# Optimization experiments

Hardware: AMD Instinct MI355X
Metric: run time of the kernel (lower is better)

Reference implementation:

```python
"""One inference step of a 2-layer hybrid streaming encoder trunk (Hymba-style parallel head groups).

Each layer: x += W_out[ retention_group(n) || shortconv_group(n) ] with n = RMSNorm(x), where both
head groups read slices of ONE combined input projection of n; then x += SqReLU-MLP(RMSNorm(x)).
A final RMSNorm is applied. Retention is multi-scale per-head exponential decay (RetNet), computed in
its chunkwise-recurrent form (chunks of CHUNK frames, scan over chunks) with rotary q/k and a
per-head group norm + swish output gate. The short-conv group computes B * conv3(C * h) with a causal
depthwise width-3 convolution.

Inputs:
  x_prompt   (BATCH, SEQ, D_MODEL)            first SEQ frames of BATCH new streams, positions 0..SEQ-1
  x_sample   (DEC_BATCH, DEC_SEQ, D_MODEL)     next frames of running streams, positions PAST_LEN..PAST_LEN+DEC_SEQ-1
  state_ret  (DEPTH, DEC_BATCH, N_RET_HEADS, RET_HEAD_DIM, RET_HEAD_DIM)  retention state after PAST_LEN frames
  state_conv (DEPTH, DEC_BATCH, CONV_K-1, CONV_WIDTH)   last 2 conv-input rows (C*h) of the past
  weights (stacked over DEPTH where per-layer).
Returns tuple:
  (y_prompt         (BATCH, SEQ, D_MODEL),
   y_sample         (DEC_BATCH, DEC_SEQ, D_MODEL),
   new_ret_prompt   (DEPTH, BATCH, N_RET_HEADS, RET_HEAD_DIM, RET_HEAD_DIM),
   new_conv_prompt  (DEPTH, BATCH, CONV_K-1, CONV_WIDTH),
   new_ret_sample   (DEPTH, DEC_BATCH, N_RET_HEADS, RET_HEAD_DIM, RET_HEAD_DIM),
   new_conv_sample  (DEPTH, DEC_BATCH, CONV_K-1, CONV_WIDTH))
"""
import jax, jax.numpy as jnp
from jax import lax

D_MODEL = 1024
BATCH = 8
SEQ = 4096
DEPTH = 2
DEC_BATCH = 16
DEC_SEQ = 16
PAST_LEN = 2048

CHUNK = 64
MIX_WIDTH = D_MODEL
RET_WIDTH = MIX_WIDTH // 2
CONV_WIDTH = MIX_WIDTH - RET_WIDTH
N_RET_HEADS = 4
RET_HEAD_DIM = RET_WIDTH // N_RET_HEADS
CONV_K = 3
D_FF = 4 * D_MODEL
ROPE_BASE = 10000.0
RMS_EPS = 1e-6
GN_EPS = 1e-5
IN_COLS = 4 * RET_WIDTH + 3 * CONV_WIDTH
SPLITS = [RET_WIDTH, 2 * RET_WIDTH, 3 * RET_WIDTH, 4 * RET_WIDTH,
          4 * RET_WIDTH + CONV_WIDTH, 4 * RET_WIDTH + 2 * CONV_WIDTH]


def rms_norm(x, w):
    xf = x.astype(jnp.float32)
    y = xf * lax.rsqrt(jnp.mean(xf * xf, axis=-1, keepdims=True) + RMS_EPS)
    return (y * w.astype(jnp.float32)).astype(x.dtype)


def retention_log_decay():
    return jnp.log(1.0 - jnp.exp2(-5.0 - jnp.arange(N_RET_HEADS, dtype=jnp.float32)))


def rope(x, pos):
    half = RET_HEAD_DIM // 2
    inv = ROPE_BASE ** (-jnp.arange(half, dtype=jnp.float32) / half)
    ang = pos.astype(jnp.float32)[:, None] * inv[None, :]
    cos = jnp.cos(ang)[None, :, None, :]
    sin = jnp.sin(ang)[None, :, None, :]
    x1, x2 = x[..., :half], x[..., half:]
    return jnp.concatenate([x1 * cos - x2 * sin, x1 * sin + x2 * cos], axis=-1)


def retention_chunkwise(q, k, v, r0, chunk):
    """o_n = sum_{m<=n} gamma^(n-m) (q_n . k_m) v_m, via chunkwise recurrence.
    q, k, v (B, L, H, d) float32; r0 (B, H, d, d). Returns o (B, L, H, d), final state."""
    b, l, h, d = q.shape
    nc = l // chunk

    def to_chunks(t):
        return t.reshape(b, nc, chunk, h, d).transpose(1, 0, 3, 2, 4)

    lg = retention_log_decay()
    idx = jnp.arange(chunk, dtype=jnp.float32)
    diff = idx[:, None] - idx[None, :]
    causal = diff >= 0
    dmat = jnp.where(causal[None], jnp.exp(jnp.where(causal, diff, 0.0)[None] * lg[:, None, None]), 0.0)
    q_dec = jnp.exp((idx[None, :] + 1.0) * lg[:, None])
    k_dec = jnp.exp((chunk - 1.0 - idx[None, :]) * lg[:, None])
    chunk_dec = jnp.exp(chunk * lg)

    def step(r, qkv):
        qc, kc, vc = qkv
        s = jnp.einsum('bhnd,bhmd->bhnm', qc, kc) * dmat[None]
        o = (jnp.einsum('bhnm,bhmv->bhnv', s, vc)
             + jnp.einsum('bhnd,bhdv->bhnv', qc * q_dec[None, :, :, None], r))
        r = (r * chunk_dec[None, :, None, None]
             + jnp.einsum('bhmd,bhmv->bhdv', kc * k_dec[None, :, :, None], vc))
        return r, o

    r_final, o = lax.scan(step, r0, (to_chunks(q), to_chunks(k), to_chunks(v)))
    o = o.transpose(1, 0, 3, 2, 4).reshape(b, l, h, d)
    return o, r_final


def hybrid_layer(x, pos, r0, conv_buf, chunk, ln1_w, w_in, conv_w, ret_norm_w, w_out,
                 ln2_w, w_up, w_down):
    b, l, _ = x.shape
    n = rms_norm(x, ln1_w)
    proj = n @ w_in
    q, k, v, g, gate_b, gate_c, hc = jnp.split(proj, SPLITS, axis=-1)

    shp = (b, l, N_RET_HEADS, RET_HEAD_DIM)
    qf = rope(q.reshape(shp).astype(jnp.float32), pos)
    kf = rope(k.reshape(shp).astype(jnp.float32), pos) * (RET_HEAD_DIM ** -0.5)
    vf = v.reshape(shp).astype(jnp.float32)
    o, r_new = retention_chunkwise(qf, kf, vf, r0.astype(jnp.float32), chunk)
    mu = jnp.mean(o, axis=-1, keepdims=True)
    oc = o - mu
    o = oc * lax.rsqrt(jnp.mean(oc * oc, axis=-1, keepdims=True) + GN_EPS)
    o = o.reshape(b, l, RET_WIDTH) * ret_norm_w.astype(jnp.float32)
    ret_out = (jax.nn.silu(g.astype(jnp.float32)) * o).astype(x.dtype)

    u = gate_c * hc
    padded = jnp.concatenate([conv_buf.astype(u.dtype), u], axis=1)
    z = padded[:, 0:l] * conv_w[:, 0]
    for j in range(1, CONV_K):
        z = z + padded[:, j:j + l] * conv_w[:, j]
    conv_out = gate_b * z
    new_buf = padded[:, l:]

    x = x + jnp.concatenate([ret_out, conv_out], axis=-1) @ w_out

    h2 = rms_norm(x, ln2_w)
    x = x + jnp.square(jax.nn.relu(h2 @ w_up)) @ w_down
    return x, r_new, new_buf


def setup_inputs(seed: int = 0) -> dict:
    key = jax.random.key(seed)
    ks = jax.random.split(key, 13)
    f32 = jnp.float32
    nrm = jax.random.normal
    return {
        "x_prompt": nrm(ks[0], (BATCH, SEQ, D_MODEL), f32),
        "x_sample": nrm(ks[1], (DEC_BATCH, DEC_SEQ, D_MODEL), f32),
        "state_ret": 0.1 * nrm(ks[2], (DEPTH, DEC_BATCH, N_RET_HEADS, RET_HEAD_DIM, RET_HEAD_DIM), f32),
        "state_conv": nrm(ks[3], (DEPTH, DEC_BATCH, CONV_K - 1, CONV_WIDTH), f32),
        "ln1_w": 1.0 + 0.02 * nrm(ks[4], (DEPTH, D_MODEL), f32),
        "w_in": nrm(ks[5], (DEPTH, D_MODEL, IN_COLS), f32) * D_MODEL ** -0.5,
        "conv_w": nrm(ks[6], (DEPTH, CONV_WIDTH, CONV_K), f32) * CONV_K ** -0.5,
        "ret_norm_w": 1.0 + 0.02 * nrm(ks[7], (DEPTH, RET_WIDTH), f32),
        "w_out": nrm(ks[8], (DEPTH, MIX_WIDTH, D_MODEL), f32) * MIX_WIDTH ** -0.5,
        "ln2_w": 1.0 + 0.02 * nrm(ks[9], (DEPTH, D_MODEL), f32),
        "w_mlp_up": nrm(ks[10], (DEPTH, D_MODEL, D_FF), f32) * D_MODEL ** -0.5,
        "w_mlp_down": nrm(ks[11], (DEPTH, D_FF, D_MODEL), f32) * D_FF ** -0.5,
        "ln_f_w": 1.0 + 0.02 * nrm(ks[12], (D_MODEL,), f32),
    }


def reference(x_prompt, x_sample, state_ret, state_conv, ln1_w, w_in, conv_w, ret_norm_w,
              w_out, ln2_w, w_mlp_up, w_mlp_down, ln_f_w):
    b_p, l_p, _ = x_prompt.shape
    b_s, l_s, _ = x_sample.shape
    pos_p = jnp.arange(l_p)
    pos_s = PAST_LEN + jnp.arange(l_s)
    chunk_p = min(CHUNK, l_p)
    chunk_s = l_s

    xp, xs = x_prompt, x_sample
    ret_p, conv_p, ret_s, conv_s = [], [], [], []
    for i in range(DEPTH):
        r0_p = jnp.zeros((b_p, N_RET_HEADS, RET_HEAD_DIM, RET_HEAD_DIM), jnp.float32)
        buf0_p = jnp.zeros((b_p, CONV_K - 1, CONV_WIDTH), x_prompt.dtype)
        xp, rp, bp = hybrid_layer(xp, pos_p, r0_p, buf0_p, chunk_p, ln1_w[i], w_in[i], conv_w[i],
                                  ret_norm_w[i], w_out[i], ln2_w[i], w_mlp_up[i], w_mlp_down[i])
        xs, rs, bs = hybrid_layer(xs, pos_s, state_ret[i], state_conv[i], chunk_s, ln1_w[i], w_in[i],
                                  conv_w[i], ret_norm_w[i], w_out[i], ln2_w[i], w_mlp_up[i],
                                  w_mlp_down[i])
        ret_p.append(rp)
        conv_p.append(bp)
        ret_s.append(rs)
        conv_s.append(bs)

    y_prompt = rms_norm(xp, ln_f_w)
    y_sample = rms_norm(xs, ln_f_w)
    new_ret_prompt = jnp.stack(ret_p).astype(state_ret.dtype)
    new_conv_prompt = jnp.stack(conv_p).astype(state_conv.dtype)
    new_ret_sample = jnp.stack(ret_s).astype(state_ret.dtype)
    new_conv_sample = jnp.stack(conv_s).astype(state_conv.dtype)
    return (y_prompt, y_sample, new_ret_prompt, new_conv_prompt, new_ret_sample, new_conv_sample)
```

## Files before the change

### kernel.hip

```cpp
#include <hip/hip_runtime.h>
#include <hip/hip_cooperative_groups.h>
#include <cstdio>
#include <cstdint>
namespace cg = cooperative_groups;
namespace pg8 {
#define PG8_LAS __attribute__((address_space(3)))
typedef unsigned short bf16_t;
typedef short bf16x8 __attribute__((ext_vector_type(8)));
typedef float f32x4 __attribute__((ext_vector_type(4)));
typedef unsigned u32x4 __attribute__((ext_vector_type(4)));
constexpr int BM = 256, BK = 64, HALF = 128, HTB = HALF * BK * 2  , STAGE_BYTES = 8 * HTB, NXCD = 8, WGM = 8;

__host__ __device__ __forceinline__ int lds_byte(int r, int c) { const int st = (r >> 4) * 2 + (c >> 5), rr = r & 15, cc = c & 31, ob = rr * 64 + cc * 2; return st * 1024 + (ob ^ (((ob >> 9) & 1) << 5)); }
__host__ __device__ __forceinline__ void stage_rc(int b, int& R, int& C) { const int st = b / 1024, sb = b % 1024, swz = sb ^ (((sb >> 9) & 1) << 5); R = (st >> 1) * 16 + swz / 64; C = (st & 1) * 32 + (swz % 64) / 2; }
__host__ __device__ __forceinline__ int perm32(int rho) { const int n = rho >> 4, i = rho & 15; return 8 * (i >> 2) + 4 * n + (i & 3); }

struct Unit { int pm, pn; };
struct Gemm { const bf16_t* A; const bf16_t* Bt; int M, N, K; };

struct StaticOrder {
    int nM, nN, nwg, G, c;
    __host__ __device__ void init(int M, int N, int G_, int c_) { nM = M / BM; nN = N / BM; nwg = nM * nN; G = G_; c = c_; }
    __host__ __device__ bool next(int i, Unit& u) const {
        const long L = (long)i * G + c; if (L >= nwg) return false;
        int wgid = (int)L; { const int q = nwg / NXCD, r = nwg % NXCD, xcd = wgid % NXCD, off = wgid / NXCD; wgid = (xcd < r ? xcd * (q + 1) : r * (q + 1) + (xcd - r) * q) + off; }
        const int nig = WGM * nN, gid = wgid / nig, fm = gid * WGM, gsz = (nM - fm) < WGM ? (nM - fm) : WGM;
        u.pm = fm + ((wgid % nig) % gsz); u.pn = (wgid % nig) / gsz; return true;
    }
    __device__ __forceinline__ void a_ready(const Unit&) const {}
    __device__ __forceinline__ void done(const Unit&) const {}
};

__device__ __forceinline__ unsigned cvt_pk_bf16(float lo, float hi) { unsigned r; asm volatile("v_cvt_pk_bf16_f32 %0, %1, %2" : "=v"(r) : "v"(lo), "v"(hi)); return r; }
typedef float f32x2 __attribute__((ext_vector_type(2)));

constexpr int DM = 1024, NBATCH = 8, SEQ = 4096, DEPTH = 2, DBATCH = 16, DSEQ = 16, PAST = 2048;
constexpr int MP = NBATCH * SEQ, MS = DBATCH * DSEQ, MT = MP + MS;
constexpr int NIN = 3584, DFF = 4096, LDP = 3072;
constexpr float RMS_EPS = 1e-6f, GN_EPS = 1e-5f;

__device__ __forceinline__ void store8bf(bf16_t* p, const f32x4 a, const f32x4 b) {
    u32x4 w; w.x = cvt_pk_bf16(a[0], a[1]); w.y = cvt_pk_bf16(a[2], a[3]); w.z = cvt_pk_bf16(b[0], b[1]); w.w = cvt_pk_bf16(b[2], b[3]);
    *(u32x4*)p = w;
}
__device__ __forceinline__ float row_rstd(const float* ssp, int r) {
    const f32x4* sp = (const f32x4*)(ssp + (size_t)r * 16);
    const f32x4 s0 = sp[0], s1 = sp[1], s2 = sp[2], s3 = sp[3];
    const f32x4 s = (s0 + s1) + (s2 + s3);
    const float tot = (s[0] + s[1]) + (s[2] + s[3]);
    return __builtin_amdgcn_rsqf(tot * (1.0f / DM) + RMS_EPS);
}
__device__ __forceinline__ float silu_f(float x) { return x * __builtin_amdgcn_rcpf(1.0f + __builtin_amdgcn_exp2f(-1.4426950408889634f * x)); }

struct EpiIn {
    static constexpr bool PERM = true, AFTER_DRAIN = false;
    bf16_t* proj; const float* ssp; const float* rcos; const float* rsin; float* nconv_p; float* nconv_s;
    __device__ __forceinline__ void operator()(const f32x4 (&acc)[2][2][4][2], const Unit& u, int wr, int wc, int fr, int fq) const {
        const int pn = u.pn, tcol = wc * 32 + 8 * fq;
#pragma unroll
        for (int ai = 0; ai < 2; ++ai)
#pragma unroll
            for (int m = 0; m < 4; ++m) {
                const int r = u.pm * BM + ai * HALF + wr * 64 + m * 16 + fr;
                const float rs = row_rstd(ssp, r);
                const f32x4 a0 = acc[ai][0][m][0] * rs, a1 = acc[ai][0][m][1] * rs, b0 = acc[ai][1][m][0] * rs, b1 = acc[ai][1][m][1] * rs;
                bf16_t* prow = proj + (size_t)r * LDP;
                if (pn < 4) {
                    const int pos = r < MP ? (r & (SEQ - 1)) : PAST + (r & (DSEQ - 1));
                    const int i0 = 32 * (wc & 1) + 8 * fq;
                    const f32x4 c0 = *(const f32x4*)(rcos + pos * 64 + i0), c1 = *(const f32x4*)(rcos + pos * 64 + i0 + 4);
                    const f32x4 s0 = *(const f32x4*)(rsin + pos * 64 + i0), s1 = *(const f32x4*)(rsin + pos * 64 + i0 + 4);
                    const f32x4 o10 = a0 * c0 - b0 * s0, o11 = a1 * c1 - b1 * s1, o20 = a0 * s0 + b0 * c0, o21 = a1 * s1 + b1 * c1;
                    const int dcol = (pn < 2 ? 0 : 512) + 128 * (2 * (pn & 1) + (wc >> 1)) + i0;
                    store8bf(prow + dcol, o10, o11); store8bf(prow + dcol + 64, o20, o21);
                } else if (pn < 10) {
                    f32x4 x0 = a0, x1 = a1, y0 = b0, y1 = b1;
                    if (pn == 6 || pn == 7) {
#pragma unroll
                        for (int e = 0; e < 4; ++e) { x0[e] = silu_f(x0[e]); x1[e] = silu_f(x1[e]); y0[e] = silu_f(y0[e]); y1[e] = silu_f(y1[e]); }
                    }
                    const int dcol = 256 * pn + tcol;
                    store8bf(prow + dcol, x0, x1); store8bf(prow + dcol + 128, y0, y1);
                } else {
                    const f32x4 u0 = a0 * b0, u1 = a1 * b1;
                    const int cc = 128 * (pn - 10) + tcol;
                    store8bf(prow + 2560 + cc, u0, u1);
                    if (r < MP) { const int t = r & (SEQ - 1); if (t >= SEQ - 2) { float* d = nconv_p + (size_t)((r >> 12) * 2 + (t - (SEQ - 2))) * 512 + cc; *(f32x4*)d = u0; *(f32x4*)(d + 4) = u1; } }
                    else { const int t = r & (DSEQ - 1); if (t >= DSEQ - 2) { float* d = nconv_s + (size_t)(((r - MP) >> 4) * 2 + (t - (DSEQ - 2))) * 512 + cc; *(f32x4*)d = u0; *(f32x4*)(d + 4) = u1; } }
                }
            }
    }
};
struct EpiRes {
    static constexpr bool PERM = false, AFTER_DRAIN = false;
    const float* xs_main; const float* xs_tail; float* X; bf16_t* xb; float* ssp;
    __device__ __forceinline__ void operator()(const f32x4 (&acc)[2][2][4][2], const Unit& u, int wr, int wc, int fr, int fq) const {
        typedef unsigned u32x2v __attribute__((ext_vector_type(2)));
#pragma unroll
        for (int ai = 0; ai < 2; ++ai)
#pragma unroll
            for (int m = 0; m < 4; ++m) {
                const int r = u.pm * BM + ai * HALF + wr * 64 + m * 16 + fr;
                const float* xs = r < MP ? xs_main + (size_t)r * DM : xs_tail + (size_t)(r - MP) * DM;
                float ss = 0.f;
#pragma unroll
                for (int bj = 0; bj < 2; ++bj)
#pragma unroll
                    for (int n = 0; n < 2; ++n) {
                        const int c = u.pn * BM + bj * HALF + wc * 32 + n * 16 + 4 * fq;
                        const f32x4 v = *(const f32x4*)(xs + c) + acc[ai][bj][m][n];
                        *(f32x4*)(X + (size_t)r * DM + c) = v;
                        u32x2v w; w.x = cvt_pk_bf16(v[0], v[1]); w.y = cvt_pk_bf16(v[2], v[3]);
                        *(u32x2v*)(xb + (size_t)r * DM + c) = w;
                        ss += (v[0] * v[0] + v[1] * v[1]) + (v[2] * v[2] + v[3] * v[3]);
                    }
                ss += __shfl_xor(ss, 16); ss += __shfl_xor(ss, 32);
                if (fq == 0) ssp[(size_t)r * 16 + 4 * u.pn + wc] = ss;
            }
    }
};
struct EpiUp {
    static constexpr bool PERM = true, AFTER_DRAIN = false;
    bf16_t* H; const float* ssp;
    __device__ __forceinline__ void operator()(const f32x4 (&acc)[2][2][4][2], const Unit& u, int wr, int wc, int fr, int fq) const {
#pragma unroll
        for (int ai = 0; ai < 2; ++ai)
#pragma unroll
            for (int m = 0; m < 4; ++m) {
                const int r = u.pm * BM + ai * HALF + wr * 64 + m * 16 + fr;
                const float rs = row_rstd(ssp, r);
                bf16_t* hrow = H + (size_t)r * DFF + u.pn * BM + wc * 32 + 8 * fq;
#pragma unroll
                for (int bj = 0; bj < 2; ++bj) {
                    f32x4 v0 = acc[ai][bj][m][0] * rs, v1 = acc[ai][bj][m][1] * rs;
#pragma unroll
                    for (int e = 0; e < 4; ++e) { const float p = fmaxf(v0[e], 0.f), q = fmaxf(v1[e], 0.f); v0[e] = p * p; v1[e] = q * q; }
                    store8bf(hrow + bj * HALF, v0, v1);
                }
            }
    }
};
template <class Epi, class Sched, bool ALIGN_EPI = false, bool SP2 = false>
__device__ __forceinline__ void gemm_phase(PG8_LAS unsigned char* lds, const Gemm g, const Sched& S, const Epi& E) {
    int tid_o = threadIdx.x; asm volatile("" : "+v"(tid_o));
    const int tid = tid_o, wid = __builtin_amdgcn_readfirstlane(tid >> 6), lane = tid & 63, wr = wid >> 2, wc = wid & 3, fr = lane & 15, fq = lane >> 4;
    const int K = g.K, nt = K / BK;
    unsigned voffA[2], voffB[2];
#pragma unroll
    for (int i = 0; i < 2; ++i) { int R, C; stage_rc(tid * 16 + i * 8192, R, C); const int Rb = Epi::PERM ? ((R & ~31) + perm32(R & 31)) : R;
        voffA[i] = (unsigned)(R * K + C) * 2u; voffB[i] = (unsigned)(Rb * K + C) * 2u; }
    const size_t kstep = (size_t)(BK * 2);
    const size_t hstep = (size_t)HALF * K * 2;
    const size_t tstep = 2 * hstep;
    const unsigned ldsw = (unsigned)wid * 1024u;
    const int aoff = lds_byte(wr * 64 + fr, fq * 8), boff = lds_byte(wc * 32 + fr, fq * 8);
#define PG8_SA(b, h) (((b) * 2 + (h)) * HTB)
#define PG8_SB(b, h) ((4 + (b) * 2 + (h)) * HTB)
#define PG8_STAGE(bufoff, gbase, voff) do { _Pragma("unroll") for (int _i = 0; _i < 2; ++_i) \
        __builtin_amdgcn_global_load_lds((const unsigned*)((const char*)(gbase) + (voff)[_i]), (PG8_LAS unsigned*)(lds + (bufoff) + ldsw + _i * 8192), 16, 0, 0); } while (0)
#define PG8_LDA(dst, b, h) do { _Pragma("unroll") for (int m = 0; m < 4; ++m) _Pragma("unroll") for (int k = 0; k < 2; ++k) dst[m][k] = *(const PG8_LAS bf16x8*)(lds + PG8_SA(b, h) + aoff + m * 2048 + k * 1024); } while (0)
#define PG8_LDB(dst, b, h) do { _Pragma("unroll") for (int n = 0; n < 2; ++n) _Pragma("unroll") for (int k = 0; k < 2; ++k) dst[n][k] = *(const PG8_LAS bf16x8*)(lds + PG8_SB(b, h) + boff + n * 2048 + k * 1024); } while (0)
#define PG8_MMA(ai, bj, At, Bt) do { __builtin_amdgcn_s_setprio(1); _Pragma("unroll") for (int m = 0; m < 4; ++m) _Pragma("unroll") for (int n = 0; n < 2; ++n) _Pragma("unroll") for (int k = 0; k < 2; ++k) \
        acc[ai][bj][m][n] = __builtin_amdgcn_mfma_f32_16x16x32_bf16(Bt[n][k], At[m][k], acc[ai][bj][m][n], 0, 0, 0); __builtin_amdgcn_s_setprio(0); } while (0)
#define PG8_WAIT_V(n) asm volatile("s_waitcnt vmcnt(" #n ")" ::: "memory")
#define PG8_WAIT_L(n) asm volatile("s_waitcnt lgkmcnt(" #n ")" ::: "memory")
#define PG8_BAR __builtin_amdgcn_s_barrier()
#define PG8_SCHED __builtin_amdgcn_sched_barrier(0)
    Unit cur, nxt; int ui = 0;
    if (!S.next(0, cur)) return;
    f32x4 acc[2][2][4][2];
#pragma unroll
    for (int a = 0; a < 2; ++a)
#pragma unroll
        for (int b = 0; b < 2; ++b)
#pragma unroll
            for (int m = 0; m < 4; ++m)
#pragma unroll
                for (int n = 0; n < 2; ++n) acc[a][b][m][n] = (f32x4){0.f, 0.f, 0.f, 0.f};
    bf16x8 At[4][2], B0[2][2], B1[2][2];
    const char* cA = (const char*)g.A + (size_t)cur.pm * tstep; const char* cB = (const char*)g.Bt + (size_t)cur.pn * tstep;
    S.a_ready(cur);
    if constexpr (SP2) {
        PG8_STAGE(PG8_SB(0, 0), cB, voffB); PG8_STAGE(PG8_SB(0, 1), cB + hstep, voffB); PG8_STAGE(PG8_SA(0, 0), cA, voffA); PG8_STAGE(PG8_SA(0, 1), cA + hstep, voffA);
        if (wr == 1) PG8_BAR;
        PG8_WAIT_V(2); PG8_BAR;
        PG8_STAGE(PG8_SB(1, 0), cB + kstep, voffB); PG8_STAGE(PG8_SA(1, 0), cA + kstep, voffA); PG8_STAGE(PG8_SB(1, 1), cB + hstep + kstep, voffB);
        PG8_WAIT_V(6); PG8_BAR;
    } else {
        PG8_STAGE(PG8_SB(0, 0), cB, voffB); PG8_STAGE(PG8_SA(0, 0), cA, voffA); PG8_STAGE(PG8_SB(0, 1), cB + hstep, voffB); PG8_STAGE(PG8_SA(0, 1), cA + hstep, voffA);
        if (wr == 1) PG8_BAR;
        PG8_WAIT_V(4); PG8_BAR;
        PG8_STAGE(PG8_SB(1, 0), cB + kstep, voffB); PG8_STAGE(PG8_SA(1, 0), cA + kstep, voffA); PG8_STAGE(PG8_SB(1, 1), cB + hstep + kstep, voffB);
        PG8_WAIT_V(6); PG8_BAR;
    }
    for (;;) {
        const bool has_next = S.next(ui + 1, nxt);
        const char* nA = has_next ? (const char*)g.A + (size_t)nxt.pm * tstep : cA; const char* nB = has_next ? (const char*)g.Bt + (size_t)nxt.pn * tstep : cB;
        for (int t = 0; t < nt; t += 2) {
            const bool last = (t == nt - 2);
// ... 94 lines not shown
        for (unsigned j = 0; j < 16; ++j) { const unsigned c = xb_ld(&bar[XB_XCNT(j)]); sum += c; cnt += (c > 0u) ? 1u : 0u; mine = (j == x) ? c : mine; }
        if (sum == G) break;
        __builtin_amdgcn_s_sleep(1);
        if ((++sp & 255u) == 0u) { if (xb_ld(&bar[XB_TMO])) break; if (sp > XB_SPIN_CAP) { atomicAdd(&bar[XB_TMO], 1u); break; } }
    }
    nloc = mine > 0u ? mine : 1u; nx = cnt > 0u ? cnt : 1u;
}

__device__ __forceinline__ void xcd_barrier(const XcdBarrier& b) {
    asm volatile("s_waitcnt vmcnt(0)" ::: "memory");
    __syncthreads();
    if (threadIdx.x == 0) {
        unsigned* bar = b.bar;
        __builtin_amdgcn_s_waitcnt(0);
        unsigned nloc = b.st[0], nx = b.st[1];
        if (nloc == 0u) { xcd_barrier_complete(bar, b.x, nloc, nx); b.st[0] = nloc; b.st[1] = nx; }
        const unsigned old = xb_add(&bar[XB_XSUB(b.x)], 1u);
        const unsigned gen = old / nloc;
        if (old + 1u == (gen + 1u) * nloc) {
            __builtin_amdgcn_fence(__ATOMIC_RELEASE, "agent");
            asm volatile("s_waitcnt vmcnt(0)" ::: "memory");
            const unsigned og = xb_add(&bar[XB_TOP], 1u);
            const unsigned tg = og / nx;
            if (og + 1u == (tg + 1u) * nx) xb_add(&bar[XB_TOPGEN], 1u);
            else XB_SPIN(xb_ld(&bar[XB_TOPGEN]) == tg, bar);
            __builtin_amdgcn_fence(__ATOMIC_ACQUIRE, "agent");
            xb_add(&bar[XB_XGEN(b.x)], 1u);
            asm volatile("s_waitcnt vmcnt(0)" ::: "memory");
        } else {
            XB_SPIN(xb_ld(&bar[XB_XGEN(b.x)]) == gen, bar);
            __builtin_amdgcn_fence(__ATOMIC_ACQUIRE, "agent");
            asm volatile("s_waitcnt vmcnt(0)" ::: "memory");
        }
    }
    __syncthreads();
}

using pg8::bf16_t; using pg8::bf16x8; using pg8::f32x4; using pg8::u32x4;
using pg8::DM; using pg8::MP; using pg8::MS; using pg8::MT; using pg8::NIN; using pg8::DFF; using pg8::LDP; using pg8::SEQ; using pg8::DSEQ;
using pg8::NBATCH; using pg8::DBATCH; using pg8::DEPTH;
#define LAS __attribute__((address_space(3)))
typedef unsigned u32x2 __attribute__((ext_vector_type(2)));
typedef float f32x2 __attribute__((ext_vector_type(2)));

constexpr int NTHR = 512;
constexpr int LDS_BYTES = 147456;
constexpr size_t O_YP = 0, O_YS = (size_t)MP * DM, O_RETP = O_YS + (size_t)MS * DM, O_CONVP = O_RETP + (size_t)DEPTH * NBATCH * 4 * 16384,
                 O_RETS = O_CONVP + (size_t)DEPTH * NBATCH * 2 * 512, O_CONVS = O_RETS + (size_t)DEPTH * DBATCH * 4 * 16384;
constexpr size_t MiB = 1u << 20;
constexpr size_t WS_WIN = 0, WS_WOUT = 14 * MiB, WS_WUP = 18 * MiB, WS_WDN = 34 * MiB;
constexpr size_t WS_COS = 50 * MiB, WS_SIN = 51 * MiB, WS_SSP = 52 * MiB, WS_SSEG = 55 * MiB;
constexpr size_t WS_CTL = 54 * MiB + 512 * 1024;
constexpr int CTL_WORDS = 8192, CW_CNT = 4096;
constexpr size_t WS_XB = 71 * MiB;
constexpr size_t WS_PROJ = 136 * MiB;
constexpr size_t WS_MIX = WS_PROJ + (size_t)MT * LDP * 2;
constexpr size_t WS_H = WS_PROJ;
constexpr size_t WS_END = WS_MIX + (size_t)MT * DM * 2;
static_assert(WS_XB + (size_t)MT * DM * 2 <= WS_PROJ && WS_END <= 512 * MiB && WS_H + (size_t)MT * DFF * 2 <= WS_END, "ws map");

__device__ __forceinline__ float bf2f(unsigned b) { return __uint_as_float(b << 16); }
__device__ __forceinline__ unsigned pk2(float lo, float hi) { return pg8::cvt_pk_bf16(lo, hi); }
__device__ __forceinline__ float ex2(float x) { return __builtin_amdgcn_exp2f(x); }
__device__ __forceinline__ f32x4 mma(const bf16x8 x, const bf16x8 y, const f32x4 c) { return __builtin_amdgcn_mfma_f32_16x16x32_bf16(x, y, c, 0, 0, 0); }
__device__ __forceinline__ bf16x8 frag(LAS unsigned char* base, int row, int stride, int kg, int kb) { return *(const LAS bf16x8*)(base + row * stride + 16 * kg + 64 * kb); }

constexpr int R_Q = 0, R_K = 17408, R_KT = 34816, R_VT = 53248, R_SP = 71680, R_RT = 80896, R_ST = 115712;
constexpr int SQ = 272, ST = 144;
__device__ __forceinline__ void ret_item(LAS unsigned char* lds, const bf16_t* proj, bf16_t* mix, int row0, int nchunks, int CL, int h, float lg2, bool full,
                                         int rinit, const float* rsrc, int nprefix, float* rdst, const float* gnw) {
    int tid_o = threadIdx.x; asm volatile("" : "+v"(tid_o));
    const int tid = tid_o, w = __builtin_amdgcn_readfirstlane(tid >> 6), lane = tid & 63, j = lane & 15, ig = lane >> 4;
    f32x4 R[8];
#pragma unroll
    for (int dt = 0; dt < 8; ++dt) {
#pragma unroll
        for (int t = 0; t < 4; ++t) {
            const int idx = (16 * dt + 4 * ig + t) * 128 + 16 * w + j;
            float v = 0.f;
            if (rinit == 2) v = rsrc[idx];
            else if (rinit == 1) { for (int s = 0; s < nprefix; ++s) v += rsrc[(size_t)s * 16384 + idx] * ex2(lg2 * 512.f * (float)(nprefix - 1 - s)); }
            R[dt][t] = v;
        }
    }
    if (full) {
#pragma unroll
        for (int dt = 0; dt < 8; ++dt) { u32x2 p; p.x = pk2(R[dt][0], R[dt][1]); p.y = pk2(R[dt][2], R[dt][3]); *(LAS u32x2*)(lds + R_RT + (16 * w + j) * SQ + (16 * dt + 4 * ig) * 2) = p; }
    }
    const float cdec = ex2(lg2 * (float)CL);
    const float kdec = ex2(lg2 * (float)(CL - 1 - lane));
    u32x4 qreg[2], kreg[2], vreg[2];
    const u32x4 zero4 = (u32x4){0u, 0u, 0u, 0u};
#define RET_LOAD(c) do { _Pragma("unroll") for (int it = 0; it < 2; ++it) { \
        const int qm = (tid + NTHR * it) >> 4, qd = (tid + NTHR * it) & 15, kd = w + 8 * it; \
        const bf16_t* rb = proj + (size_t)(row0 + (c) * 64) * LDP + h * 128; \
        qreg[it] = (full && qm < CL) ? *(const u32x4*)(rb + (size_t)qm * LDP + 8 * qd) : zero4; \
        kreg[it] = (lane < CL) ? *(const u32x4*)(rb + (size_t)lane * LDP + 512 + 8 * kd) : zero4; \
        vreg[it] = (lane < CL) ? *(const u32x4*)(rb + (size_t)lane * LDP + 1024 + 8 * kd) : zero4; } } while (0)
    RET_LOAD(0);
    for (int c = 0; c < nchunks; ++c) {
#pragma unroll
        for (int it = 0; it < 2; ++it) {
            const int qm = (tid + NTHR * it) >> 4, qd = (tid + NTHR * it) & 15, kd = w + 8 * it;
            if (full) { *(LAS u32x4*)(lds + R_Q + qm * SQ + 16 * qd) = qreg[it]; *(LAS u32x4*)(lds + R_K + lane * SQ + 16 * kd) = kreg[it]; }
#pragma unroll
            for (int e = 0; e < 4; ++e) {
                const unsigned kw = kreg[it][e], vw = vreg[it][e];
                const unsigned kp = pk2(bf2f(kw & 0xffffu) * kdec, bf2f(kw >> 16) * kdec);
                *(LAS unsigned short*)(lds + R_KT + (8 * kd + 2 * e) * ST + 2 * lane) = (unsigned short)(kp & 0xffffu);
                *(LAS unsigned short*)(lds + R_KT + (8 * kd + 2 * e + 1) * ST + 2 * lane) = (unsigned short)(kp >> 16);
                *(LAS unsigned short*)(lds + R_VT + (8 * kd + 2 * e) * ST + 2 * lane) = (unsigned short)(vw & 0xffffu);
                *(LAS unsigned short*)(lds + R_VT + (8 * kd + 2 * e + 1) * ST + 2 * lane) = (unsigned short)(vw >> 16);
// ... 118 lines not shown
#pragma unroll
            for (int e = 0; e < 4; ++e) {
                const float u0 = bf2f(uu[e] & 0xffffu), u1 = bf2f(uu[e] >> 16), b0 = bf2f(bb[e] & 0xffffu), b1 = bf2f(bb[e] >> 16);
                res[2 * e] = b0 * (w0[2 * e] * um2[2 * e] + w1[2 * e] * um1[2 * e] + w2[2 * e] * u0);
                res[2 * e + 1] = b1 * (w0[2 * e + 1] * um2[2 * e + 1] + w1[2 * e + 1] * um1[2 * e + 1] + w2[2 * e + 1] * u1);
                um2[2 * e] = um1[2 * e]; um1[2 * e] = u0; um2[2 * e + 1] = um1[2 * e + 1]; um1[2 * e + 1] = u1;
            }
            u32x4 o; o.x = pk2(res[0], res[1]); o.y = pk2(res[2], res[3]); o.z = pk2(res[4], res[5]); o.w = pk2(res[6], res[7]);
            *(u32x4*)(mix + row * DM + 512 + c0) = o;
        }
    }
}

__device__ __forceinline__ void conv_weight(const float* W, int K, int N, bf16_t* Wt, const float* ksc, int mode, int gtid, int nthr) {
    const int nitems = (K / 8) * N;
    for (int it = gtid; it < nitems; it += nthr) {
        const int ko = it / N, np = it - ko * N, k0 = ko * 8;
        int col = np; float cs = 1.f;
        if (mode == 1) {
            const int pn = np >> 8, bj = (np >> 7) & 1, t = np & 127;
            if (pn < 4) { col = (pn < 2 ? 0 : 512) + 128 * (2 * (pn & 1) + (t >> 6)) + 64 * bj + (t & 63); if (pn >= 2) cs = 0.08838834764831845f; }
            else if (pn >= 10) col = (bj ? 3072 : 2560) + 128 * (pn - 10) + t;
        }
        float v[8];
#pragma unroll
        for (int e = 0; e < 8; ++e) v[e] = W[(size_t)(k0 + e) * N + col] * (ksc ? ksc[k0 + e] : 1.f) * cs;
        u32x4 o; o.x = pk2(v[0], v[1]); o.y = pk2(v[2], v[3]); o.z = pk2(v[4], v[5]); o.w = pk2(v[6], v[7]);
        *(u32x4*)(Wt + (size_t)np * K + k0) = o;
    }
}
__device__ __forceinline__ float wave_sum(float v) {
#pragma unroll
    for (int o = 1; o < 64; o <<= 1) v += __shfl_xor(v, o);
    return v;
}

struct Args { const float* in[13]; float* out; unsigned char* ws; };

__global__ void __launch_bounds__(NTHR, 2) hymba_fwd(Args args) {
    extern __shared__ __attribute__((aligned(16))) unsigned char lds_raw[];
    LAS unsigned char* lds = (LAS unsigned char*)lds_raw;
    cg::grid_group grid = cg::this_grid();
    const int tid = threadIdx.x, lane = tid & 63, wave = __builtin_amdgcn_readfirstlane(tid >> 6);
    const int G = gridDim.x, bx = blockIdx.x;
    const int gtid = bx * NTHR + tid, nthr = G * NTHR, gw = bx * 8 + wave, ngw = G * 8;
    unsigned char* ws = args.ws;
    const float* x_prompt = args.in[0]; const float* x_sample = args.in[1]; const float* state_ret = args.in[2]; const float* state_conv = args.in[3];
    const float* ln1_w = args.in[4]; const float* w_in = args.in[5]; const float* conv_w = args.in[6]; const float* ret_norm_w = args.in[7];
    const float* w_out = args.in[8]; const float* ln2_w = args.in[9]; const float* w_up = args.in[10]; const float* w_dn = args.in[11]; const float* ln_f_w = args.in[12];
    float* out = args.out;
    bf16_t* WtIn = (bf16_t*)(ws + WS_WIN); bf16_t* WtOut = (bf16_t*)(ws + WS_WOUT); bf16_t* WtUp = (bf16_t*)(ws + WS_WUP); bf16_t* WtDn = (bf16_t*)(ws + WS_WDN);
    float* rcos = (float*)(ws + WS_COS); float* rsin = (float*)(ws + WS_SIN); float* ssp = (float*)(ws + WS_SSP); float* sseg = (float*)(ws + WS_SSEG);
    bf16_t* xb = (bf16_t*)(ws + WS_XB); bf16_t* proj = (bf16_t*)(ws + WS_PROJ); bf16_t* mix = (bf16_t*)(ws + WS_MIX); bf16_t* Hb = (bf16_t*)(ws + WS_H);
    unsigned* ctl = (unsigned*)(ws + WS_CTL);
    volatile LAS unsigned* MISC = (volatile LAS unsigned*)(lds + 131072 + 512);
    if (tid < 64) MISC[tid] = 0u;
    if (bx == 0) { for (int i = tid; i < CTL_WORDS; i += NTHR) ctl[i] = 0u; }
    __syncthreads();
    float* X = out;

#pragma unroll 1
    for (int l = 0; l < DEPTH; ++l) {
        conv_weight(w_in + (size_t)l * DM * NIN, DM, NIN, WtIn + (size_t)l * NIN * DM, ln1_w + l * DM, 1, gtid, nthr);
        conv_weight(w_out + (size_t)l * DM * DM, DM, DM, WtOut + (size_t)l * DM * DM, nullptr, 0, gtid, nthr);
        conv_weight(w_up + (size_t)l * DM * DFF, DM, DFF, WtUp + (size_t)l * DFF * DM, ln2_w + l * DM, 0, gtid, nthr);
        conv_weight(w_dn + (size_t)l * DFF * DM, DFF, DM, WtDn + (size_t)l * DM * DFF, nullptr, 0, gtid, nthr);
    }
    for (int it = gtid; it < SEQ * 64; it += nthr) {
        const int pos = it >> 6, i = it & 63;
        const float inv = ex2(-(float)i * (13.287712379549449f / 64.0f));
        const float ang = (float)pos * inv;
        const double rev = (double)ang * 0.15915494309189535;
        const float fr = (float)(rev - __builtin_floor(rev));
        rcos[it] = __builtin_amdgcn_cosf(fr); rsin[it] = __builtin_amdgcn_sinf(fr);
    }
    for (int r = gw; r < MT; r += ngw) {
        const float* xr = r < MP ? x_prompt + (size_t)r * DM : x_sample + (size_t)(r - MP) * DM;
        float s = 0.f;
#pragma unroll
        for (int q = 0; q < 4; ++q) {
            const f32x4 v = *(const f32x4*)(xr + 256 * q + 4 * lane);
            u32x2 p; p.x = pk2(v[0], v[1]); p.y = pk2(v[2], v[3]);
            *(u32x2*)(xb + (size_t)r * DM + 256 * q + 4 * lane) = p;
            s += (v[0] * v[0] + v[1] * v[1]) + (v[2] * v[2] + v[3] * v[3]);
        }
        s = wave_sum(s);
        if (lane < 16) ssp[(size_t)r * 16 + lane] = lane == 0 ? s : 0.f;
    }
    grid.sync();
    XcdBarrier bar = xcd_barrier_post(ctl, MISC + 8);

#pragma unroll 1
    for (int l = 0; l < DEPTH; ++l) {
        {
            pg8::Gemm g{xb, WtIn + (size_t)l * NIN * DM, MT, NIN, DM}; pg8::StaticOrder S; S.init(MT, NIN, G, bx);
            pg8::EpiIn E{proj, ssp, rcos, rsin, out + O_CONVP + (size_t)l * NBATCH * 1024, out + O_CONVS + (size_t)l * DBATCH * 1024};
            pg8::gemm_phase<pg8::EpiIn, pg8::StaticOrder, true, true>(lds, g, S, E);
        }
        xcd_barrier(bar);
        for (int it = bx; it < 288; it += G) {
            if (it < 224) {
                const int b = it / 28, rem = it - b * 28, h = rem / 7, sg = rem - h * 7;
                ret_item(lds, proj, mix, b * SEQ + sg * 512, 8, 64, h, head_lg2(h), false, 0, nullptr, 0, sseg + (size_t)((b * 4 + h) * 8 + sg) * 16384, nullptr);
            } else {
                const int si = it - 224, b = si >> 2, h = si & 3;
                ret_item(lds, proj, mix, MP + b * DSEQ, 1, DSEQ, h, head_lg2(h), true, 2, state_ret + (size_t)((l * DBATCH + b) * 4 + h) * 16384, 0,
                         out + O_RETS + (size_t)((l * DBATCH + b) * 4 + h) * 16384, ret_norm_w + l * 512);
            }
        }
        conv_phase(proj, mix, conv_w + (size_t)l * 512 * 3, state_conv + (size_t)l * DBATCH * 1024, gtid, nthr);
        xcd_barrier(bar);
        for (int it = bx; it < 256; it += G) {
            const int b = it >> 5, h = (it >> 3) & 3, sg = it & 7;
            ret_item(lds, proj, mix, b * SEQ + sg * 512, 8, 64, h, head_lg2(h), true, sg > 0 ? 1 : 0, sseg + (size_t)((b * 4 + h) * 8) * 16384, sg,
                     sg == 7 ? out + O_RETP + (size_t)((l * NBATCH + b) * 4 + h) * 16384 : nullptr, ret_norm_w + l * 512);
        }
        xcd_barrier(bar);
        {
            pg8::Gemm g{mix, WtOut + (size_t)l * DM * DM, MT, DM, DM}; pg8::StaticOrder S; S.init(MT, DM, G, bx);
            pg8::EpiRes E{l == 0 ? x_prompt : X, l == 0 ? x_sample : X + (size_t)MP * DM, X, xb, ssp};
            pg8::gemm_phase<pg8::EpiRes, pg8::StaticOrder, true, true>(lds, g, S, E);
        }
        xcd_barrier(bar);
        {
            pg8::Gemm g{xb, WtUp + (size_t)l * DFF * DM, MT, DFF, DM}; pg8::StaticOrder S; S.init(MT, DFF, G, bx);
            pg8::EpiUp E{Hb, ssp};
            pg8::gemm_phase<pg8::EpiUp, pg8::StaticOrder, true, true>(lds, g, S, E);
        }
        xcd_barrier(bar);
        {
            pg8::Gemm g{Hb, WtDn + (size_t)l * DM * DFF, MT, DM, DFF}; pg8::StaticOrder S; S.init(MT, DM, G, bx);
            pg8::EpiRes E{X, X + (size_t)MP * DM, X, xb, ssp};
            pg8::gemm_phase<pg8::EpiRes, pg8::StaticOrder, true, true>(lds, g, S, E);
        }
        xcd_barrier(bar);
    }
    for (int r = gw; r < MT; r += ngw) {
        const float rs = pg8::row_rstd(ssp, r);
        float* xr = X + (size_t)r * DM;
#pragma unroll
        for (int q = 0; q < 4; ++q) {
            const f32x4 v = *(const f32x4*)(xr + 256 * q + 4 * lane), wv = *(const f32x4*)(ln_f_w + 256 * q + 4 * lane);
            *(f32x4*)(xr + 256 * q + 4 * lane) = v * rs * wv;
        }
    }
}

extern "C" void kernel_launch(void* const* d_in, const int* in_sizes, int n_in, void* d_out, int out_size, void* d_ws, size_t ws_size, hipStream_t stream) {
    static int grid = 0;
    if (grid == 0) {
        int dev = 0, cus = 0, per_cu = 0;
        if (n_in != 13 || ws_size < WS_END) { fprintf(stderr, "kernel_launch: unexpected n_in %d / ws_size %zu (need %zu)\n", n_in, ws_size, (size_t)WS_END); grid = -1; return; }
        hipGetDevice(&dev);
        hipDeviceGetAttribute(&cus, hipDeviceAttributeMultiprocessorCount, dev);
        hipFuncSetAttribute((const void*)hymba_fwd, hipFuncAttributeMaxDynamicSharedMemorySize, LDS_BYTES);
        hipOccupancyMaxActiveBlocksPerMultiprocessor(&per_cu, (const void*)hymba_fwd, NTHR, LDS_BYTES);
        if (per_cu < 1) { fprintf(stderr, "kernel_launch: occupancy query says %d blocks/CU\n", per_cu); per_cu = 1; }
        (void)hipGetLastError();
        grid = cus;
    }
    if (grid < 0) return;
    Args a{};
    for (int i = 0; i < 13; ++i) a.in[i] = (const float*)d_in[i];
    a.out = (float*)d_out; a.ws = (unsigned char*)d_ws;
    void* kargs[] = {&a};
    hipError_t e = hipLaunchCooperativeKernel((const void*)hymba_fwd, dim3(grid), dim3(NTHR), kargs, LDS_BYTES, stream);
    if (e != hipSuccess) fprintf(stderr, "cooperative launch failed: %s (grid %d)\n", hipGetErrorString(e), grid);
}
```

Measured before the change: 2.721 ms.

## Split-K the tail decode row-block across workgroups with atomic partial reduction

Each of the four per-layer GEMMs now covers only the prompt rows with the static tile order. The leftover 256-row decode block is computed separately as K-sliced units, with different workgroups taking different K slices. Each slice writes fp32 partial tiles to workspace and bumps a per-tile atomic counter; the last arriving workgroup sums the partials with coherent loads and runs the original epilogue. This aims to shrink the tail imbalance from the odd 129th row block, at the cost of extra partial-tile traffic, atomics and a serialized reduction on the final workgroup.

```diff
diff --git a/kernel.hip b/kernel.hip
--- a/kernel.hip
+++ b/kernel.hip
@@ -16,12 +16,17 @@
 __host__ __device__ __forceinline__ int perm32(int rho) { const int n = rho >> 4, i = rho & 15; return 8 * (i >> 2) + 4 * n + (i & 3); }
 
 struct Unit { int pm, pn; };
-struct Gemm { const bf16_t* A; const bf16_t* Bt; int M, N, K; };
+struct Gemm { const bf16_t* A; const bf16_t* Bt; int M, N, K, Kloop; };
 
 struct StaticOrder {
     int nM, nN, nwg, G, c;
-    __host__ __device__ void init(int M, int N, int G_, int c_) { nM = M / BM; nN = N / BM; nwg = nM * nN; G = G_; c = c_; }
-    __host__ __device__ bool next(int i, Unit& u) const {
+    __host__ __device__ __forceinline__ void init(int M, int N, int G_, int c_) { nM = M / BM; nN = N / BM; nwg = nM * nN; G = G_; c = c_; }
+    __host__ __device__ __forceinline__ void map(int L, int& pm, int& pn) const {
+        int wgid = L; { const int q = nwg / NXCD, r = nwg % NXCD, xcd = wgid % NXCD, off = wgid / NXCD; wgid = (xcd < r ? xcd * (q + 1) : r * (q + 1) + (xcd - r) * q) + off; }
+        const int nig = WGM * nN, gid = wgid / nig, fm = gid * WGM, gsz = (nM - fm) < WGM ? (nM - fm) : WGM;
+        pm = fm + ((wgid % nig) % gsz); pn = (wgid % nig) / gsz;
+    }
+    __host__ __device__ __forceinline__ bool next(int i, Unit& u) const {
         const long L = (long)i * G + c; if (L >= nwg) return false;
         int wgid = (int)L; { const int q = nwg / NXCD, r = nwg % NXCD, xcd = wgid % NXCD, off = wgid / NXCD; wgid = (xcd < r ? xcd * (q + 1) : r * (q + 1) + (xcd - r) * q) + off; }
         const int nig = WGM * nN, gid = wgid / nig, fm = gid * WGM, gsz = (nM - fm) < WGM ? (nM - fm) : WGM;
@@ -55,7 +60,7 @@
 struct EpiIn {
     static constexpr bool PERM = true, AFTER_DRAIN = false;
     bf16_t* proj; const float* ssp; const float* rcos; const float* rsin; float* nconv_p; float* nconv_s;
-    __device__ __forceinline__ void operator()(const f32x4 (&acc)[2][2][4][2], const Unit& u, int wr, int wc, int fr, int fq) const {
+    __device__ __forceinline__ void operator()(f32x4 (&acc)[2][2][4][2], const Unit& u, int wr, int wc, int fr, int fq) const {
         const int pn = u.pn, tcol = wc * 32 + 8 * fq;
 #pragma unroll
         for (int ai = 0; ai < 2; ++ai)
@@ -94,7 +99,7 @@
 struct EpiRes {
     static constexpr bool PERM = false, AFTER_DRAIN = false;
     const float* xs_main; const float* xs_tail; float* X; bf16_t* xb; float* ssp;
-    __device__ __forceinline__ void operator()(const f32x4 (&acc)[2][2][4][2], const Unit& u, int wr, int wc, int fr, int fq) const {
+    __device__ __forceinline__ void operator()(f32x4 (&acc)[2][2][4][2], const Unit& u, int wr, int wc, int fr, int fq) const {
         typedef unsigned u32x2v __attribute__((ext_vector_type(2)));
 #pragma unroll
         for (int ai = 0; ai < 2; ++ai)
@@ -122,7 +127,7 @@
 struct EpiUp {
     static constexpr bool PERM = true, AFTER_DRAIN = false;
     bf16_t* H; const float* ssp;
-    __device__ __forceinline__ void operator()(const f32x4 (&acc)[2][2][4][2], const Unit& u, int wr, int wc, int fr, int fq) const {
+    __device__ __forceinline__ void operator()(f32x4 (&acc)[2][2][4][2], const Unit& u, int wr, int wc, int fr, int fq) const {
 #pragma unroll
         for (int ai = 0; ai < 2; ++ai)
 #pragma unroll
@@ -138,13 +143,64 @@
                     store8bf(hrow + bj * HALF, v0, v1);
                 }
             }
+    }
+};
+
+struct SliceOrder {
+    int first, nN, c;
+    __device__ __forceinline__ bool next(int i, Unit& u) const { const int idx = c - first; u.pm = MP / BM; u.pn = idx; return i == 0 && idx >= 0 && idx < nN; }
+    __device__ __forceinline__ void a_ready(const Unit&) const {}
+    __device__ __forceinline__ void done(const Unit&) const {}
+};
+__device__ __forceinline__ void ld16_coh(const f32x4* p, f32x4 (&t)[16]) {
+    const f32x4 *p0 = p, *p1 = p + 256, *p2 = p + 512, *p3 = p + 768;
+    asm volatile(
+        "global_load_dwordx4 %0, %16, off sc1\n\tglobal_load_dwordx4 %1, %16, off offset:1024 sc1\n\tglobal_load_dwordx4 %2, %16, off offset:2048 sc1\n\tglobal_load_dwordx4 %3, %16, off offset:3072 sc1\n\t"
+        "global_load_dwordx4 %4, %17, off sc1\n\tglobal_load_dwordx4 %5, %17, off offset:1024 sc1\n\tglobal_load_dwordx4 %6, %17, off offset:2048 sc1\n\tglobal_load_dwordx4 %7, %17, off offset:3072 sc1\n\t"
+        "global_load_dwordx4 %8, %18, off sc1\n\tglobal_load_dwordx4 %9, %18, off offset:1024 sc1\n\tglobal_load_dwordx4 %10, %18, off offset:2048 sc1\n\tglobal_load_dwordx4 %11, %18, off offset:3072 sc1\n\t"
+        "global_load_dwordx4 %12, %19, off sc1\n\tglobal_load_dwordx4 %13, %19, off offset:1024 sc1\n\tglobal_load_dwordx4 %14, %19, off offset:2048 sc1\n\tglobal_load_dwordx4 %15, %19, off offset:3072 sc1\n\t"
+        "s_waitcnt vmcnt(0)"
+        : "=&v"(t[0]), "=&v"(t[1]), "=&v"(t[2]), "=&v"(t[3]), "=&v"(t[4]), "=&v"(t[5]), "=&v"(t[6]), "=&v"(t[7]),
+          "=&v"(t[8]), "=&v"(t[9]), "=&v"(t[10]), "=&v"(t[11]), "=&v"(t[12]), "=&v"(t[13]), "=&v"(t[14]), "=&v"(t[15])
+        : "v"(p0), "v"(p1), "v"(p2), "v"(p3) : "memory");
+}
+template <class E> struct SplitEpi {
+    static constexpr bool PERM = E::PERM, AFTER_DRAIN = false;
+    E e; float* part; unsigned* cnt; int slice, nsl;
+    __device__ __forceinline__ void operator()(f32x4 (&acc)[2][2][4][2], const Unit& u, int wr, int wc, int fr, int fq) const {
+        const int wid = wr * 4 + wc, lane = fq * 16 + fr;
+        f32x4* base = (f32x4*)part + (size_t)(u.pn * 8 + wid) * 32 * 64 + lane;
+        const size_t sstride = (size_t)16 * 8 * 32 * 64;
+        f32x4* dst = base + (size_t)slice * sstride;
+#pragma unroll
+        for (int q = 0; q < 32; ++q) asm volatile("global_store_dwordx4 %0, %1, off sc1\n\ts_nop 2" :: "v"(dst + q * 64), "v"(acc[q >> 4][(q >> 3) & 1][(q >> 1) & 3][q & 1]) : "memory");
+        asm volatile("s_waitcnt vmcnt(0)" ::: "memory");
+        unsigned old = 0u;
+        if (lane == 0) old = __hip_atomic_fetch_add(cnt + u.pn * 8 + wid, 1u, __ATOMIC_RELAXED, __HIP_MEMORY_SCOPE_AGENT);
+        old = (unsigned)__builtin_amdgcn_readfirstlane((int)old);
+        if (old + 1u == (unsigned)nsl) {
+            __builtin_amdgcn_fence(__ATOMIC_ACQUIRE, "agent");
+#pragma unroll
+            for (int q = 0; q < 32; ++q) acc[q >> 4][(q >> 3) & 1][(q >> 1) & 3][q & 1] = (f32x4){0.f, 0.f, 0.f, 0.f};
+#pragma unroll 1
+            for (int sl = 0; sl < nsl; ++sl) {
+                const f32x4* src = base + (size_t)sl * sstride;
+#pragma unroll
+                for (int hb = 0; hb < 2; ++hb) {
+                    f32x4 t[16]; ld16_coh(src + hb * 16 * 64, t);
+#pragma unroll
+                    for (int i = 0; i < 16; ++i) { const int q = hb * 16 + i; acc[q >> 4][(q >> 3) & 1][(q >> 1) & 3][q & 1] += t[i]; }
+                }
+            }
+            e(acc, u, wr, wc, fr, fq);
+        }
     }
 };
 template <class Epi, class Sched, bool ALIGN_EPI = false, bool SP2 = false>
 __device__ __forceinline__ void gemm_phase(PG8_LAS unsigned char* lds, const Gemm g, const Sched& S, const Epi& E) {
     int tid_o = threadIdx.x; asm volatile("" : "+v"(tid_o));
     const int tid = tid_o, wid = __builtin_amdgcn_readfirstlane(tid >> 6), lane = tid & 63, wr = wid >> 2, wc = wid & 3, fr = lane & 15, fq = lane >> 4;
-    const int K = g.K, nt = K / BK;
+    const int K = g.K, nt = g.Kloop / BK;
     unsigned voffA[2], voffB[2];
 #pragma unroll
     for (int i = 0; i < 2; ++i) { int R, C; stage_rc(tid * 16 + i * 8192, R, C); const int Rb = Epi::PERM ? ((R & ~31) + perm32(R & 31)) : R;
@@ -345,12 +401,13 @@
 constexpr size_t WS_COS = 50 * MiB, WS_SIN = 51 * MiB, WS_SSP = 52 * MiB, WS_SSEG = 55 * MiB;
 constexpr size_t WS_CTL = 54 * MiB + 512 * 1024;
 constexpr int CTL_WORDS = 8192, CW_CNT = 4096;
+constexpr size_t WS_PART = 400 * MiB;
 constexpr size_t WS_XB = 71 * MiB;
 constexpr size_t WS_PROJ = 136 * MiB;
 constexpr size_t WS_MIX = WS_PROJ + (size_t)MT * LDP * 2;
 constexpr size_t WS_H = WS_PROJ;
 constexpr size_t WS_END = WS_MIX + (size_t)MT * DM * 2;
-static_assert(WS_XB + (size_t)MT * DM * 2 <= WS_PROJ && WS_END <= 512 * MiB && WS_H + (size_t)MT * DFF * 2 <= WS_END, "ws map");
+static_assert(WS_END <= WS_PART && WS_PART + 64 * MiB <= 512 * MiB && WS_XB + (size_t)MT * DM * 2 <= WS_PROJ && WS_END <= 512 * MiB && WS_H + (size_t)MT * DFF * 2 <= WS_END, "ws map");
 
 __device__ __forceinline__ float bf2f(unsigned b) { return __uint_as_float(b << 16); }
 __device__ __forceinline__ unsigned pk2(float lo, float hi) { return pg8::cvt_pk_bf16(lo, hi); }
@@ -575,11 +632,12 @@
     bf16_t* WtIn = (bf16_t*)(ws + WS_WIN); bf16_t* WtOut = (bf16_t*)(ws + WS_WOUT); bf16_t* WtUp = (bf16_t*)(ws + WS_WUP); bf16_t* WtDn = (bf16_t*)(ws + WS_WDN);
     float* rcos = (float*)(ws + WS_COS); float* rsin = (float*)(ws + WS_SIN); float* ssp = (float*)(ws + WS_SSP); float* sseg = (float*)(ws + WS_SSEG);
     bf16_t* xb = (bf16_t*)(ws + WS_XB); bf16_t* proj = (bf16_t*)(ws + WS_PROJ); bf16_t* mix = (bf16_t*)(ws + WS_MIX); bf16_t* Hb = (bf16_t*)(ws + WS_H);
-    unsigned* ctl = (unsigned*)(ws + WS_CTL);
+    unsigned* ctl = (unsigned*)(ws + WS_CTL); float* part = (float*)(ws + WS_PART);
     volatile LAS unsigned* MISC = (volatile LAS unsigned*)(lds + 131072 + 512);
     if (tid < 64) MISC[tid] = 0u;
     if (bx == 0) { for (int i = tid; i < CTL_WORDS; i += NTHR) ctl[i] = 0u; }
     __syncthreads();
+    int kslice = 256; asm volatile("" : "+s"(kslice));
     float* X = out;
 
 #pragma unroll 1
@@ -616,9 +674,15 @@
 #pragma unroll 1
     for (int l = 0; l < DEPTH; ++l) {
         {
-            pg8::Gemm g{xb, WtIn + (size_t)l * NIN * DM, MT, NIN, DM}; pg8::StaticOrder S; S.init(MT, NIN, G, bx);
+            const bf16_t* Bw = WtIn + (size_t)l * NIN * DM;
             pg8::EpiIn E{proj, ssp, rcos, rsin, out + O_CONVP + (size_t)l * NBATCH * 1024, out + O_CONVS + (size_t)l * DBATCH * 1024};
-            pg8::gemm_phase<pg8::EpiIn, pg8::StaticOrder, true, true>(lds, g, S, E);
+            { pg8::Gemm g{xb, Bw, MP, NIN, DM, DM}; pg8::StaticOrder S; S.init(MP, NIN, G, bx); pg8::gemm_phase<pg8::EpiIn, pg8::StaticOrder, true, true>(lds, g, S, E); }
+#pragma unroll 1
+            for (int s = 0; s < DM / 256; ++s) {
+                pg8::Gemm g{xb + s * 256, Bw + s * 256, MT, NIN, DM, kslice}; pg8::SliceOrder S{s * (NIN / 256), NIN / 256, bx};
+                pg8::SplitEpi<pg8::EpiIn> E2{E, part, ctl + CW_CNT + (l * 4 + 0) * 128, s, DM / 256};
+                pg8::gemm_phase<pg8::SplitEpi<pg8::EpiIn>, pg8::SliceOrder, false, true>(lds, g, S, E2);
+            }
         }
         xcd_barrier(bar);
         for (int it = bx; it < 288; it += G) {
@@ -640,21 +704,39 @@
         }
         xcd_barrier(bar);
         {
-            pg8::Gemm g{mix, WtOut + (size_t)l * DM * DM, MT, DM, DM}; pg8::StaticOrder S; S.init(MT, DM, G, bx);
+            const bf16_t* Bw = WtOut + (size_t)l * DM * DM;
             pg8::EpiRes E{l == 0 ? x_prompt : X, l == 0 ? x_sample : X + (size_t)MP * DM, X, xb, ssp};
-            pg8::gemm_phase<pg8::EpiRes, pg8::StaticOrder, true, true>(lds, g, S, E);
+            { pg8::Gemm g{mix, Bw, MP, DM, DM, DM}; pg8::StaticOrder S; S.init(MP, DM, G, bx); pg8::gemm_phase<pg8::EpiRes, pg8::StaticOrder, true, true>(lds, g, S, E); }
+#pragma unroll 1
+            for (int s = 0; s < DM / 256; ++s) {
+                pg8::Gemm g{mix + s * 256, Bw + s * 256, MT, DM, DM, kslice}; pg8::SliceOrder S{s * (DM / 256), DM / 256, bx};
+                pg8::SplitEpi<pg8::EpiRes> E2{E, part, ctl + CW_CNT + (l * 4 + 1) * 128, s, DM / 256};
+                pg8::gemm_phase<pg8::SplitEpi<pg8::EpiRes>, pg8::SliceOrder, false, true>(lds, g, S, E2);
+            }
         }
         xcd_barrier(bar);
         {
-            pg8::Gemm g{xb, WtUp + (size_t)l * DFF * DM, MT, DFF, DM}; pg8::StaticOrder S; S.init(MT, DFF, G, bx);
+            const bf16_t* Bw = WtUp + (size_t)l * DFF * DM;
             pg8::EpiUp E{Hb, ssp};
-            pg8::gemm_phase<pg8::EpiUp, pg8::StaticOrder, true, true>(lds, g, S, E);
+            { pg8::Gemm g{xb, Bw, MP, DFF, DM, DM}; pg8::StaticOrder S; S.init(MP, DFF, G, bx); pg8::gemm_phase<pg8::EpiUp, pg8::StaticOrder, true, true>(lds, g, S, E); }
+#pragma unroll 1
+            for (int s = 0; s < DM / 256; ++s) {
+                pg8::Gemm g{xb + s * 256, Bw + s * 256, MT, DFF, DM, kslice}; pg8::SliceOrder S{s * (DFF / 256), DFF / 256, bx};
+                pg8::SplitEpi<pg8::EpiUp> E2{E, part, ctl + CW_CNT + (l * 4 + 2) * 128, s, DM / 256};
+                pg8::gemm_phase<pg8::SplitEpi<pg8::EpiUp>, pg8::SliceOrder, false, true>(lds, g, S, E2);
+            }
         }
         xcd_barrier(bar);
         {
-            pg8::Gemm g{Hb, WtDn + (size_t)l * DM * DFF, MT, DM, DFF}; pg8::StaticOrder S; S.init(MT, DM, G, bx);
+            const bf16_t* Bw = WtDn + (size_t)l * DM * DFF;
             pg8::EpiRes E{X, X + (size_t)MP * DM, X, xb, ssp};
-            pg8::gemm_phase<pg8::EpiRes, pg8::StaticOrder, true, true>(lds, g, S, E);
+            { pg8::Gemm g{Hb, Bw, MP, DM, DFF, DFF}; pg8::StaticOrder S; S.init(MP, DM, G, bx); pg8::gemm_phase<pg8::EpiRes, pg8::StaticOrder, true, true>(lds, g, S, E); }
+#pragma unroll 1
+            for (int s = 0; s < 4; ++s) {
+                pg8::Gemm g{Hb + s * 1024, Bw + s * 1024, MT, DM, DFF, 4 * kslice}; pg8::SliceOrder S{s * (DM / 256), DM / 256, bx};
+                pg8::SplitEpi<pg8::EpiRes> E2{E, part, ctl + CW_CNT + (l * 4 + 3) * 128, s, 4};
+                pg8::gemm_phase<pg8::SplitEpi<pg8::EpiRes>, pg8::SliceOrder, false, true>(lds, g, S, E2);
+            }
         }
         xcd_barrier(bar);
     }
```

New measurement: 2.704 ms. Within noise of the previous version (-0.6%).
